# Kernel tuning notes

Measured on AMD Instinct MI355X. Metric: run time of the kernel, lower is better.

## Reference

```python
import math
import jax, jax.numpy as jnp
from jax import lax


D_MODEL = 1024
BATCH = 16
SEQ = 2048
DEPTH = 2

N_META = 16
MLA_HEADS = 8
MLA_NOPE = 64
MLA_ROPE = 32
MLA_V = 64
MLA_Q_RANK = 256
MLA_KV_RANK = 256
ROPE_THETA = 10000.0
Q_BLOCK = 128
MASK_VALUE = -1e9
S5_WIDTH = 512
S5_GROUP = 16
S5_GROUPS = S5_WIDTH // S5_GROUP
S5_STATE = 64
S5_DT_MIN = 1e-3
S5_DT_MAX = 1e-1
HG_HEADS = 4
HG_KEY = 128
HG_VAL = 128
HG_CHUNK = 64
HG_QK = HG_HEADS * HG_KEY
HG_VW = HG_HEADS * HG_VAL
HG_F_MIN = 1e-6
N_BRANCH = 3
D_FF = -(-(8 * D_MODEL) // (3 * 256)) * 256
ALPHA = (2 * DEPTH) ** 0.25
BETA = (8 * DEPTH) ** -0.25
MLA_IN = MLA_Q_RANK + MLA_KV_RANK + MLA_ROPE
S5_IN = S5_WIDTH
HG_IN = 2 * HG_QK + 2 * HG_VW
GATE_IN = N_BRANCH * D_MODEL
D_IN = MLA_IN + S5_IN + HG_IN + GATE_IN
SPLIT_IN = [MLA_IN, MLA_IN + S5_IN, MLA_IN + S5_IN + HG_IN]


def layer_norm(x, g, b, eps=1e-5):
    xf = x.astype(jnp.float32)
    mu = jnp.mean(xf, axis=-1, keepdims=True)
    var = jnp.mean(jnp.square(xf - mu), axis=-1, keepdims=True)
    return ((xf - mu) * lax.rsqrt(var + eps) * g.astype(jnp.float32) + b.astype(jnp.float32)).astype(x.dtype)


def rms_norm(x, g, eps=1e-6):
    xf = x.astype(jnp.float32)
    return (xf * lax.rsqrt(jnp.mean(jnp.square(xf), axis=-1, keepdims=True) + eps) * g.astype(jnp.float32)).astype(x.dtype)


def rope_tables(pos):
    inv = ROPE_THETA ** (-(jnp.arange(0, MLA_ROPE, 2, dtype=jnp.float32) / MLA_ROPE))
    ang = pos.astype(jnp.float32)[..., None] * inv
    return jnp.cos(ang), jnp.sin(ang)


def apply_rope(x, cos, sin):
    x1, x2 = jnp.split(x.astype(jnp.float32), 2, axis=-1)
    return jnp.concatenate([x1 * cos - x2 * sin, x1 * sin + x2 * cos], axis=-1).astype(x.dtype)


def mla_mixer(z, cos, sin, q_norm, w_uq, kv_norm, w_ukv):
    B_, L_, _ = z.shape
    c_q, c_kv, k_r = jnp.split(z, [MLA_Q_RANK, MLA_Q_RANK + MLA_KV_RANK], axis=-1)
    q = (rms_norm(c_q, q_norm) @ w_uq).reshape(B_, L_, MLA_HEADS, MLA_NOPE + MLA_ROPE)
    q_nope, q_rope = jnp.split(q, [MLA_NOPE], axis=-1)
    q_rope = apply_rope(q_rope, cos[:, :, None, :], sin[:, :, None, :])
    kv = (rms_norm(c_kv, kv_norm) @ w_ukv).reshape(B_, L_, MLA_HEADS, MLA_NOPE + MLA_V)
    k_nope, v = jnp.split(kv, [MLA_NOPE], axis=-1)
    k_rope = apply_rope(k_r, cos, sin)
    scale = (MLA_NOPE + MLA_ROPE) ** -0.5
    key_idx = jnp.arange(L_)

    def attend(qn, qr, q_start):
        s = (jnp.einsum('bqhd,bkhd->bhqk', qn, k_nope) + jnp.einsum('bqhr,bkr->bhqk', qr, k_rope)).astype(jnp.float32) * scale
        q_idx = q_start + jnp.arange(qn.shape[1])
        s = jnp.where(key_idx[None, :] <= q_idx[:, None], s, MASK_VALUE)
        p = jax.nn.softmax(s, axis=-1).astype(v.dtype)
        return jnp.einsum('bhqk,bkhd->bqhd', p, v)

    o_meta = attend(q_nope[:, :N_META], q_rope[:, :N_META], 0).reshape(B_, N_META, MLA_HEADS * MLA_V)
    n_blk = (L_ - N_META) // Q_BLOCK

    def blocks(t):
        return t[:, N_META:].reshape((B_, n_blk, Q_BLOCK) + t.shape[2:]).swapaxes(0, 1)

    starts = N_META + Q_BLOCK * jnp.arange(n_blk, dtype=jnp.int32)
    o_real = lax.map(lambda a: attend(a[0], a[1], a[2]), (blocks(q_nope), blocks(q_rope), starts))
    o_real = o_real.swapaxes(0, 1).reshape(B_, L_ - N_META, MLA_HEADS * MLA_V)
    return jnp.concatenate([o_meta, o_real], axis=1)


def s5_mixer(u, lam_re, lam_im, log_dt, b_re, b_im, c_re, c_im, d_skip, w_glu):
    f32 = jnp.float32
    B_, L_, _ = u.shape
    lr = jnp.minimum(lam_re.astype(f32), -1e-4)
    li = lam_im.astype(f32)
    dt = jnp.exp(log_dt.astype(f32))[:, None]
    mag = jnp.exp(lr * dt)
    ab_r = mag * jnp.cos(li * dt)
    ab_i = mag * jnp.sin(li * dt)
    den = lr * lr + li * li
    nr = ab_r - 1.0
    coef_r = ((nr * lr + ab_i * li) / den)[..., None]
    coef_i = ((ab_i * lr - nr * li) / den)[..., None]
    bb_r = coef_r * b_re.astype(f32) - coef_i * b_im.astype(f32)
    bb_i = coef_r * b_im.astype(f32) + coef_i * b_re.astype(f32)
    uf = u.astype(f32)
    ug = uf.reshape(B_, L_, S5_GROUPS, S5_GROUP)
    bu_r = jnp.einsum('blgc,gnc->blgn', ug, bb_r)
    bu_i = jnp.einsum('blgc,gnc->blgn', ug, bb_i)
    a_r = jnp.broadcast_to(ab_r[None, None], (1, L_, S5_GROUPS, S5_STATE))
    a_i = jnp.broadcast_to(ab_i[None, None], (1, L_, S5_GROUPS, S5_STATE))

    def combine(e1, e2):
        a1r, a1i, b1r, b1i = e1
        a2r, a2i, b2r, b2i = e2
        return (a2r * a1r - a2i * a1i, a2r * a1i + a2i * a1r,
                a2r * b1r - a2i * b1i + b2r, a2r * b1i + a2i * b1r + b2i)

    _, _, x_r, x_i = lax.associative_scan(combine, (a_r, a_i, bu_r, bu_i), axis=1)
    y = jnp.einsum('blgn,gcn->blgc', x_r, c_re.astype(f32)) - jnp.einsum('blgn,gcn->blgc', x_i, c_im.astype(f32))
    y = y.reshape(B_, L_, S5_WIDTH) + d_skip.astype(f32) * uf
    y = jax.nn.gelu(y)
    y = y * jax.nn.sigmoid(y @ w_glu.astype(f32))
    return y.astype(u.dtype)


def hgrn2_chunk(state, q, k, v, log_f):
    cum = jnp.cumsum(log_f, axis=2)
    n = q.shape[2]
    causal = jnp.tril(jnp.ones((n, n), dtype=bool))[None, None, :, :, None]
    rel = cum[:, :, :, None, :] - cum[:, :, None, :, :]
    decay = jnp.where(causal, jnp.exp(jnp.minimum(rel, 0.0)), 0.0)
    scores = jnp.einsum('bhtk,bhsk,bhtsk->bhts', q, k, decay)
    out = jnp.einsum('bhts,bhsv->bhtv', scores, v) + jnp.einsum('bhtk,bhkv->bhtv', q * jnp.exp(cum), state)
    last = cum[:, :, -1:, :]
    new_state = jnp.exp(last[:, :, 0, :, None]) * state + jnp.einsum('bhsk,bhsv->bhkv', k * jnp.exp(last - cum), v)
    return new_state, out


def hgrn2_mixer(z, lb, out_norm):
    f32 = jnp.float32
    B_, L_, _ = z.shape
    q, zf, v, g = jnp.split(z.astype(f32), [HG_QK, 2 * HG_QK, 2 * HG_QK + HG_VW], axis=-1)
    lb = lb.astype(f32)
    f = lb + (1.0 - lb) * jax.nn.sigmoid(zf)
    log_f = jnp.log(jnp.maximum(f, HG_F_MIN))
    k = (1.0 - lb) * jax.nn.sigmoid(-zf)

    def heads(t, d):
        return t.reshape(B_, L_, HG_HEADS, d).transpose(0, 2, 1, 3)

    q, k, log_f, v = heads(q, HG_KEY), heads(k, HG_KEY), heads(log_f, HG_KEY), heads(v, HG_VAL)
    s0 = jnp.zeros((B_, HG_HEADS, HG_KEY, HG_VAL), f32)
    s_meta, o_meta = hgrn2_chunk(s0, q[:, :, :N_META], k[:, :, :N_META], v[:, :, :N_META], log_f[:, :, :N_META])
    n_chunks = (L_ - N_META) // HG_CHUNK

    def to_chunks(t):
        return t[:, :, N_META:].reshape(B_, HG_HEADS, n_chunks, HG_CHUNK, t.shape[-1]).transpose(2, 0, 1, 3, 4)

    def step(s, xs):
        return hgrn2_chunk(s, xs[0], xs[1], xs[2], xs[3])

    _, o_real = lax.scan(step, s_meta, (to_chunks(q), to_chunks(k), to_chunks(v), to_chunks(log_f)))
    o_real = o_real.transpose(1, 2, 0, 3, 4).reshape(B_, HG_HEADS, L_ - N_META, HG_VAL)
    o = jnp.concatenate([o_meta, o_real], axis=2).transpose(0, 2, 1, 3)
    o = rms_norm(o, out_norm.reshape(HG_HEADS, HG_VAL))
    return (o.reshape(B_, L_, HG_VW) * jax.nn.silu(g)).astype(z.dtype)


def setup_inputs(seed: int = 0) -> dict:
    key = jax.random.key(seed)
    ks = iter(jax.random.split(key, 40))
    f32 = jnp.float32

    def nrm(shape, scale):
        return scale * jax.random.normal(next(ks), shape, f32)

    def gain(shape):
        return 1.0 + nrm(shape, 0.02)

    L = DEPTH
    x = nrm((BATCH, SEQ, D_MODEL), 1.0)
    positions = jnp.broadcast_to(jnp.arange(SEQ, dtype=jnp.int32)[None], (BATCH, SEQ))
    meta_tokens = nrm((N_META, D_MODEL), 1.0)
    ln_in_g = gain((D_MODEL,))
    ln_in_b = nrm((D_MODEL,), 0.02)
    w_in = nrm((L, D_MODEL, D_IN), D_MODEL ** -0.5)
    mla_q_norm = gain((L, MLA_Q_RANK))
    mla_w_uq = nrm((L, MLA_Q_RANK, MLA_HEADS * (MLA_NOPE + MLA_ROPE)), MLA_Q_RANK ** -0.5)
    mla_kv_norm = gain((L, MLA_KV_RANK))
    mla_w_ukv = nrm((L, MLA_KV_RANK, MLA_HEADS * (MLA_NOPE + MLA_V)), MLA_KV_RANK ** -0.5)
    s5_lam_re = -0.5 + nrm((L, S5_GROUPS, S5_STATE), 0.01)
    s5_lam_im = jnp.pi * jnp.arange(S5_STATE, dtype=f32)[None, None, :] + nrm((L, S5_GROUPS, S5_STATE), 0.01)
    s5_log_dt = jax.random.uniform(next(ks), (L, S5_GROUPS), f32, math.log(S5_DT_MIN), math.log(S5_DT_MAX))
    s5_b_re = nrm((L, S5_GROUPS, S5_STATE, S5_GROUP), (2 * S5_GROUP) ** -0.5)
    s5_b_im = nrm((L, S5_GROUPS, S5_STATE, S5_GROUP), (2 * S5_GROUP) ** -0.5)
    s5_c_re = nrm((L, S5_GROUPS, S5_GROUP, S5_STATE), S5_STATE ** -0.5)
    s5_c_im = nrm((L, S5_GROUPS, S5_GROUP, S5_STATE), S5_STATE ** -0.5)
    s5_d = nrm((L, S5_WIDTH), 1.0)
    s5_w_glu = nrm((L, S5_WIDTH, S5_WIDTH), S5_WIDTH ** -0.5)
    hg_lb_logits = nrm((L, HG_QK), 0.1)
    hg_out_norm = gain((L, HG_VW))
    w_br_mla = nrm((L, MLA_HEADS * MLA_V, D_MODEL), BETA * (MLA_HEADS * MLA_V) ** -0.5)
    w_br_s5 = nrm((L, S5_WIDTH, D_MODEL), BETA * S5_WIDTH ** -0.5)
    w_br_hg = nrm((L, HG_VW, D_MODEL), BETA * HG_VW ** -0.5)
    w_out = nrm((L, D_MODEL, D_MODEL), BETA * D_MODEL ** -0.5)
    ln1_g = gain((L, D_MODEL))
    ln1_b = nrm((L, D_MODEL), 0.02)
    w_ffn_gate = nrm((L, D_MODEL, D_FF), D_MODEL ** -0.5)
    w_ffn_up = nrm((L, D_MODEL, D_FF), D_MODEL ** -0.5)
    w_ffn_down = nrm((L, D_FF, D_MODEL), BETA * D_FF ** -0.5)
    ln2_g = gain((L, D_MODEL))
    ln2_b = nrm((L, D_MODEL), 0.02)
    return {'x': x, 'positions': positions, 'meta_tokens': meta_tokens,
            'ln_in_g': ln_in_g, 'ln_in_b': ln_in_b, 'w_in': w_in,
            'mla_q_norm': mla_q_norm, 'mla_w_uq': mla_w_uq, 'mla_kv_norm': mla_kv_norm, 'mla_w_ukv': mla_w_ukv,
            's5_lam_re': s5_lam_re, 's5_lam_im': s5_lam_im, 's5_log_dt': s5_log_dt,
            's5_b_re': s5_b_re, 's5_b_im': s5_b_im, 's5_c_re': s5_c_re, 's5_c_im': s5_c_im,
            's5_d': s5_d, 's5_w_glu': s5_w_glu,
# ... rest of the reference not shown
```

## Files before the change

### kernel.hip

```cpp
#include <hip/hip_runtime.h>
#include <hip/hip_cooperative_groups.h>
#include <cstdint>
#include <cstdio>
namespace cg = cooperative_groups;
#ifndef DBL_C
#define DBL_C 0
#endif
#ifndef DBL_HG
#define DBL_HG 0
#endif
#ifndef PH_PRO
#define PH_PRO 1
#endif
#ifndef PH_A
#define PH_A 1
#endif
#ifndef PH_B
#define PH_B 1
#endif
#ifndef PH_C
#define PH_C 1
#endif
#ifndef PH_D
#define PH_D 1
// ... 315 lines not shown
                f32x4 rs0, rs1;
#pragma unroll
                for (int e = 0; e < 4; ++e) { rs0[e] = rsqrtf(ssq[T + col + e] * (1.f / 256.f) + 1e-6f); rs1[e] = rsqrtf(ssq[T + col + 4 + e] * (1.f / 256.f) + 1e-6f); }
#pragma unroll
                for (int ai = 0; ai < 2; ++ai)
#pragma unroll
                    for (int m = 0; m < 4; ++m) { const int r = EPI_ROWS(ai, m);
                        *(u32x4*)(vt + ((size_t)r * VTP + col)) = pack8(acc[ai][bj][m][0] * rs0, acc[ai][bj][m][1] * rs1); }
            }
        } else {
            const int g = u.pm / 9, rt = u.pm - g * 9;
#pragma unroll
            for (int ai = 0; ai < 2; ++ai)
#pragma unroll
                for (int m = 0; m < 4; ++m) {
                    const int R = rt * 256 + ai * 128 + wr * 64 + m * 16 + fr;
                    if (R < LSEQ) { float* p = ebuf + ((size_t)(g * LSEQ + R) * 128 + wc * 32 + 8 * fq);
                        *(f32x4*)p = acc[ai][0][m][0]; *(f32x4*)(p + 4) = acc[ai][0][m][1]; }
                }
        }
    }
};
struct SchedB {
    const char* A; const char* B; int lda, ldb, nt, tag, G, c;
    DI bool next(int i, GUnit& u) const {
        const int L = i * G + c; u.tag = tag;
        if (tag == 0) { if (L >= 387) return false; u.pm = L / 3; u.pn = L % 3; u.a = A + (size_t)u.pm * 256 * 512 * 2; u.b = B + (size_t)u.pn * 256 * 256 * 2; return true; }
        if (L >= 258) return false;
        if (tag == 1) { u.pm = L / 2; u.pn = L % 2; u.a = A + (size_t)u.pm * 256 * 512 * 2; u.b = B + (size_t)u.pn * 256 * 256 * 2; return true; }
        u.pm = L % 2; u.pn = L / 2; u.a = A + (size_t)u.pm * 256 * 256 * 2; u.b = B + (size_t)u.pn * 256 * 512 * 2; return true;
    }
};

struct EpiS5Y {
    bf16_t* yg;
    DI void operator()(const f32x4 (&acc)[2][2][4][2], const GUnit& u, int wr, int wc, int fr, int fq) const {
        const int g = u.pm / 9, rt = u.pm - g * 9;
#pragma unroll
        for (int ai = 0; ai < 2; ++ai)
#pragma unroll
            for (int m = 0; m < 4; ++m) {
                const int R = rt * 256 + ai * 128 + wr * 64 + m * 16 + fr;
                if (R < LSEQ) {
                    const int b = R / NCHK, chunk = R - b * NCHK;
#pragma unroll
                    for (int bj = 0; bj < 2; ++bj) {
                        const int col = bj * 128 + wc * 32 + 8 * fq, t = col >> 4, co = col & 15;
                        f32x4 v0 = acc[ai][bj][m][0], v1 = acc[ai][bj][m][1];
#pragma unroll
                        for (int e = 0; e < 4; ++e) { v0[e] = gelu_tanh(v0[e]); v1[e] = gelu_tanh(v1[e]); }
                        *(u32x4*)(yg + ((size_t)(b * LSEQ + chunk * 16 + t) * 512 + g * 16 + co)) = pack8(v0, v1);
                    }
                }
            }
    }
};
struct SchedS5 {
    const char* ug; const char* mat; int lda, ldb, nt, tag, G, c;
    DI bool next(int i, GUnit& u) const {
        const int L = i * G + c; if (L >= 288) return false;
        const int g = L / 9, rt = L - g * 9; u.tag = tag; u.pm = L; u.pn = 0;
        u.a = ug + ((size_t)g * SROWS + rt * 256) * 384 * 2; u.b = mat + (size_t)g * 256 * ldb * 2; return true;
    }
};

struct EpiGlu {
    const bf16_t* yg; bf16_t* out;
    DI void operator()(const f32x4 (&acc)[2][2][4][2], const GUnit& u, int wr, int wc, int fr, int fq) const {
#pragma unroll
        for (int ai = 0; ai < 2; ++ai)
#pragma unroll
            for (int m = 0; m < 4; ++m) { const int r = EPI_ROWS(ai, m);
#pragma unroll
                for (int bj = 0; bj < 2; ++bj) { const size_t off = (size_t)r * 512 + EPI_COL(bj);
                    const u32x4 y = *(const u32x4*)(yg + off); const f32x4 a0 = acc[ai][bj][m][0], a1 = acc[ai][bj][m][1];
                    f32x4 v0, v1;
                    v0[0] = bflo(y.x) * sigm(a0[0]); v0[1] = bfhi(y.x) * sigm(a0[1]); v0[2] = bflo(y.y) * sigm(a0[2]); v0[3] = bfhi(y.y) * sigm(a0[3]);
                    v1[0] = bflo(y.z) * sigm(a1[0]); v1[1] = bfhi(y.z) * sigm(a1[1]); v1[2] = bflo(y.w) * sigm(a1[2]); v1[3] = bfhi(y.w) * sigm(a1[3]);
                    *(u32x4*)(out + off) = pack8(v0, v1); } }
    }
};

struct EpiF {
    bf16_t* gateb; bf16_t* mixed; const float* st; const float* cs; const float* bw;
    DI void operator()(const f32x4 (&acc)[2][2][4][2], const GUnit& u, int wr, int wc, int fr, int fq) const {
        const int j = u.tag;
        CV4 cvv[2]; if (st && (j & 1) == 0) { cvv[0] = cv_load(cs, bw, (j >> 1) * 1024 + EPI_COL(0)); cvv[1] = cv_load(cs, bw, (j >> 1) * 1024 + EPI_COL(1)); }
#pragma unroll
        for (int ai = 0; ai < 2; ++ai)
#pragma unroll
            for (int m = 0; m < 4; ++m) { const int r = EPI_ROWS(ai, m);
                float mu = 0.f, rs = 1.f; if (st && (j & 1) == 0) ln_stats(st, r, mu, rs);
#pragma unroll
                for (int bj = 0; bj < 2; ++bj) { const size_t off = (size_t)r * 1024 + EPI_COL(bj);
                    f32x4 a0 = acc[ai][bj][m][0], a1 = acc[ai][bj][m][1];
                    if ((j & 1) == 0) {
                        if (st) ln_fix2(a0, a1, mu, rs, cvv[bj]);
#pragma unroll
                        for (int e = 0; e < 4; ++e) { a0[e] = sigm(a0[e]); a1[e] = sigm(a1[e]); }
                        *(u32x4*)(gateb + off) = pack8(a0, a1);
                    } else {
                        const u32x4 gt = *(const u32x4*)(gateb + off);
                        a0[0] *= bflo(gt.x); a0[1] *= bfhi(gt.x); a0[2] *= bflo(gt.y); a0[3] *= bfhi(gt.y);
                        a1[0] *= bflo(gt.z); a1[1] *= bfhi(gt.z); a1[2] *= bflo(gt.w); a1[3] *= bfhi(gt.w);
                        if (j > 1) { const u32x4 mx = *(const u32x4*)(mixed + off);
                            a0[0] += bflo(mx.x); a0[1] += bfhi(mx.x); a0[2] += bflo(mx.y); a0[3] += bfhi(mx.y);
                            a1[0] += bflo(mx.z); a1[1] += bfhi(mx.z); a1[2] += bflo(mx.w); a1[3] += bfhi(mx.w); }
                        *(u32x4*)(mixed + off) = pack8(a0, a1);
                    } } }
    }
};
struct SchedF {
    const char* A; const char* B; int lda, ldb, nt, j, G, c;
    DI bool next(int i, GUnit& u) const {
        const int tI = i * G + c; if (tI >= 516) return false;
        u.pm = tI >> 2; u.pn = tI & 3; u.tag = j;
        u.a = A + (size_t)u.pm * 256 * lda * 2; u.b = B + (size_t)u.pn * 256 * ldb * 2; return true;
    }
};

struct EpiRes {
    float* hres; bf16_t* hbf; const float* st_in; const float* g_in; const float* b_in; float* st_out;
    DI void operator()(const f32x4 (&acc)[2][2][4][2], const GUnit& u, int wr, int wc, int fr, int fq) const {
        CV4 gb[2]; if (st_in) { gb[0] = cv_load(g_in, b_in, EPI_COL(0)); gb[1] = cv_load(g_in, b_in, EPI_COL(1)); }
#pragma unroll
        for (int ai = 0; ai < 2; ++ai)
#pragma unroll
            for (int m = 0; m < 4; ++m) { const int r = EPI_ROWS(ai, m);
                float mu = 0.f, rs = 1.f; if (st_in) ln_stats(st_in, r, mu, rs);
                float a1 = 0.f, a2 = 0.f;
#pragma unroll
                for (int bj = 0; bj < 2; ++bj) { const int col = EPI_COL(bj); float* p = hres + (size_t)r * 1024 + col;
                    f32x4 h0 = *(const f32x4*)p, h1 = *(const f32x4*)(p + 4);
                    if (st_in) { h0 = (h0 - mu) * rs * gb[bj].c0 + gb[bj].b0; h1 = (h1 - mu) * rs * gb[bj].c1 + gb[bj].b1; }
                    const f32x4 r0 = h0 * ALPHA + acc[ai][bj][m][0], r1 = h1 * ALPHA + acc[ai][bj][m][1];
                    *(f32x4*)p = r0; *(f32x4*)(p + 4) = r1;
                    *(u32x4*)(hbf + (size_t)r * 1024 + col) = pack8(r0, r1);
                    a1 += (r0[0] + r0[1]) + (r0[2] + r0[3]) + (r1[0] + r1[1]) + (r1[2] + r1[3]);
                    a2 += (r0[0] * r0[0] + r0[1] * r0[1]) + (r0[2] * r0[2] + r0[3] * r0[3]) + (r1[0] * r1[0] + r1[1] * r1[1]) + (r1[2] * r1[2] + r1[3] * r1[3]); }
                a1 += __shfl_xor(a1, 16); a1 += __shfl_xor(a1, 32); a2 += __shfl_xor(a2, 16); a2 += __shfl_xor(a2, 32);
                if (fq == 0) { atomicAdd(st_out + (size_t)r * 2, a1); atomicAdd(st_out + (size_t)r * 2 + 1, a2); } }
    }
};
struct EpiFfn1 {
    bf16_t* hff; const float* st; const float* cs; const float* bw;
    DI void operator()(const f32x4 (&acc)[2][2][4][2], const GUnit& u, int wr, int wc, int fr, int fq) const {
        const CV4 cvg = cv_load(cs, bw, EPI_COL(0)), cvu = cv_load(cs, bw, EPI_COL(1));
#pragma unroll
        for (int ai = 0; ai < 2; ++ai)
#pragma unroll
            for (int m = 0; m < 4; ++m) { const int r = EPI_ROWS(ai, m);
                f32x4 v0, v1; f32x4 g0 = acc[ai][0][m][0], g1 = acc[ai][0][m][1], u0 = acc[ai][1][m][0], u1 = acc[ai][1][m][1];
                { float mu, rs; ln_stats(st, r, mu, rs); ln_fix2(g0, g1, mu, rs, cvg); ln_fix2(u0, u1, mu, rs, cvu); }
#pragma unroll
                for (int e = 0; e < 4; ++e) { v0[e] = g0[e] * sigm(g0[e]) * u0[e]; v1[e] = g1[e] * sigm(g1[e]) * u1[e]; }
                *(u32x4*)(hff + ((size_t)r * DFF + u.pn * 128 + wc * 32 + 8 * fq)) = pack8(v0, v1); }
    }
};

template <class F> DI void tconv(bf16_t* dst, int N, int K, int gtid_, int gthreads, F f) {
    const int gtid = blockIdx.x * 512 + otid(); gthreads = ogrid() * 512;
    const int kb8 = K / 8; const long total = (long)N * kb8;
    for (long idx = gtid; idx < total; idx += gthreads) {
        const int n = (int)(idx % N), kb = (int)(idx / N);
        float v[8];
#pragma unroll
        for (int i = 0; i < 8; ++i) v[i] = f(n, kb * 8 + i);
        u32x4 w; w.x = pk2(v[0], v[1]); w.y = pk2(v[2], v[3]); w.z = pk2(v[4], v[5]); w.w = pk2(v[6], v[7]);
        *(u32x4*)(dst + ((size_t)n * K + kb * 8)) = w;
    }
}

template <class F> DI void colvec(float* cs, float* bw, int N, int K, const float* g, const float* b, LAS unsigned char* lds, F f) {
    LAS float* red = (LAS float*)lds;
    const int tid = otid(), nn = tid & 31, ks = tid >> 5, G = ogrid(), kper = K >> 4;
    for (int task = blockIdx.x; task * 32 < N; task += G) {
        const int n = task * 32 + nn; float a = 0.f, c = 0.f;
#pragma unroll 8
        for (int kk = 0; kk < kper; ++kk) { const int k = ks * kper + kk; const float w = f(n, k); a += bflo(pk2(w * g[k], 0.f)); c += b[k] * w; }
        __syncthreads();
        red[(ks * 32 + nn) * 2] = a; red[(ks * 32 + nn) * 2 + 1] = c;
        __syncthreads();
        if (tid < 32) { float sa = 0.f, sc = 0.f;
#pragma unroll
            for (int j = 0; j < 16; ++j) { sa += red[(j * 32 + tid) * 2]; sc += red[(j * 32 + tid) * 2 + 1]; }
            cs[task * 32 + tid] = sa; bw[task * 32 + tid] = sc; }
    }
    __syncthreads();
}
DI void convert_weights(KP p, int l, int part, LAS unsigned char* lds) {
    const int gtid = 0, gthreads = 0;
    p = kp_launder(p);
    unsigned char* ws = p->ws; float* cv = (float*)(ws + O_COLV);
    if (part == 0) {
    { const float* w = (const float*)p->in[5] + (size_t)l * 1024 * 6176; const float* g2 = (const float*)p->in[30] + (l - 1) * 1024; const float* b2 = (const float*)p->in[31] + (l - 1) * 1024; const bool fold = l > 0;
      auto fin = [=](int n, int k) -> float { const int src = n < 512 ? 544 + n : (n < 2560 ? 1056 + (n - 512) : (n < 3104 ? n - 2560 : -1)); return src < 0 ? 0.f : w[(size_t)k * 6176 + src]; };
      auto fgate = [=](int n, int k) -> float { return w[(size_t)k * 6176 + 3104 + n]; };
      tconv((bf16_t*)(ws + W_WIN), 3328, 1024, gtid, gthreads, [=](int n, int k) -> float { const float v = fin(n, k); return fold ? v * g2[k] : v; });
      tconv((bf16_t*)(ws + W_WGATE), 3072, 1024, gtid, gthreads, [=](int n, int k) -> float { const float v = fgate(n, k); return fold ? v * g2[k] : v; });
      if (fold) { colvec(cv + CV_IN, cv + CV_IN + 3328, 3328, 1024, g2, b2, lds, fin); colvec(cv + CV_GATE, cv + CV_GATE + 3072, 3072, 1024, g2, b2, lds, fgate); } }
    { const float* w = (const float*)p->in[7] + (size_t)l * 256 * 768; const float* g = (const float*)p->in[6] + l * 256;
      tconv((bf16_t*)(ws + W_WUQ), 768, 256, gtid, gthreads, [=](int n, int k) -> float { return w[(size_t)k * 768 + n] * g[k] * QSCALE; }); }
    { const float* w = (const float*)p->in[9] + (size_t)l * 256 * 1024; const float* g = (const float*)p->in[8] + l * 256;
      tconv((bf16_t*)(ws + W_WK), 512, 256, gtid, gthreads, [=](int n, int k) -> float { return w[(size_t)k * 1024 + (n >> 6) * 128 + (n & 63)] * g[k]; });
      tconv((bf16_t*)(ws + W_WV), 512, 256, gtid, gthreads, [=](int n, int k) -> float { return w[(size_t)k * 1024 + (n >> 6) * 128 + 64 + (n & 63)] * g[k]; }); }
    { const float* w = (const float*)p->in[18] + (size_t)l * 512 * 512;
      tconv((bf16_t*)(ws + W_WGLU), 512, 512, gtid, gthreads, [=](int n, int k) -> float { return w[(size_t)k * 512 + n]; }); }
#pragma unroll
    for (int br = 0; br < 3; ++br) { const float* w = (const float*)p->in[21 + br] + (size_t)l * 512 * 1024;
      tconv((bf16_t*)(ws + W_WBR) + (size_t)br * 1024 * 512, 1024, 512, gtid, gthreads, [=](int n, int k) -> float { return w[(size_t)k * 1024 + n]; }); }
    { const float* w = (const float*)p->in[24] + (size_t)l * 1024 * 1024;
      tconv((bf16_t*)(ws + W_WOUT), 1024, 1024, gtid, gthreads, [=](int n, int k) -> float { return w[(size_t)k * 1024 + n]; }); }
    } else {
    { const float* wg = (const float*)p->in[27] + (size_t)l * 1024 * DFF; const float* wu = (const float*)p->in[28] + (size_t)l * 1024 * DFF; const float* g1 = (const float*)p->in[25] + l * 1024; const float* b1 = (const float*)p->in[26] + l * 1024;
      auto fgu = [=](int n, int k) -> float { const int pn = n >> 8, r = n & 255; return r < 128 ? wg[(size_t)k * DFF + pn * 128 + r] : wu[(size_t)k * DFF + pn * 128 + r - 128]; };
      tconv((bf16_t*)(ws + W_WGU), 5632, 1024, gtid, gthreads, [=](int n, int k) -> float { return fgu(n, k) * g1[k]; });
      colvec(cv + CV_GU, cv + CV_GU + 5632, 5632, 1024, g1, b1, lds, fgu); }
    { const float* w = (const float*)p->in[29] + (size_t)l * DFF * 1024;
      tconv((bf16_t*)(ws + W_WD), 1024, DFF, gtid, gthreads, [=](int n, int k) -> float { return w[(size_t)k * 1024 + n]; }); }
    }
}

DI void s5_build(KP p, int l, int g, LAS unsigned char* lds) {
    p = kp_launder(p);
    LAS float* PT = (LAS float*)lds;
    LAS float* BB = PT + 64 * 17 * 2;
    LAS float* KT = BB + 64 * 16 * 2;
    const int tid = otid();
    const float* lam_re = (const float*)p->in[10] + (size_t)(l * 32 + g) * 64;
    const float* lam_im = (const float*)p->in[11] + (size_t)(l * 32 + g) * 64;
    const float dt = expf(((const float*)p->in[12])[l * 32 + g]);
    const float* b_re = (const float*)p->in[13] + (size_t)(l * 32 + g) * 64 * 16;
    const float* b_im = (const float*)p->in[14] + (size_t)(l * 32 + g) * 64 * 16;
    const float* c_re = (const float*)p->in[15] + (size_t)(l * 32 + g) * 16 * 64;
    const float* c_im = (const float*)p->in[16] + (size_t)(l * 32 + g) * 16 * 64;
    const float* dsk = (const float*)p->in[17] + (size_t)l * 512 + g * 16;
    __syncthreads();
    for (int idx = tid; idx < 64 * 17; idx += 512) {
        const int n = idx / 17, tau = idx - n * 17;
        const float lr = fminf(lam_re[n], -1e-4f), li = lam_im[n];
        const float mag = expf(lr * dt * (float)tau); float s, c; sincosf(li * dt * (float)tau, &s, &c);
        PT[idx * 2] = mag * c; PT[idx * 2 + 1] = mag * s;
    }
    for (int idx = tid; idx < 64 * 16; idx += 512) {
        const int n = idx >> 4;
        const float lr = fminf(lam_re[n], -1e-4f), li = lam_im[n];
        const float mag = expf(lr * dt); float s, c; sincosf(li * dt, &s, &c);
        const float abr = mag * c, abi = mag * s, den = lr * lr + li * li, nr = abr - 1.f;
        const float cr = (nr * lr + abi * li) / den, ci = (abi * lr - nr * li) / den;
        const float br = b_re[idx], bi = b_im[idx];
        BB[idx * 2] = cr * br - ci * bi; BB[idx * 2 + 1] = cr * bi + ci * br;
    }
    __syncthreads();
    for (int idx = tid; idx < 4096; idx += 512) {
        const int tau = idx >> 8, co = (idx >> 4) & 15, ci = idx & 15;
        float acc = 0.f;
        for (int n = 0; n < 64; ++n) {
            const float pr = PT[(n * 17 + tau) * 2], pi = PT[(n * 17 + tau) * 2 + 1], br = BB[(n * 16 + ci) * 2], bi = BB[(n * 16 + ci) * 2 + 1];
            const float xr = pr * br - pi * bi, xi = pr * bi + pi * br;
            acc += c_re[co * 64 + n] * xr - c_im[co * 64 + n] * xi;
        }
        KT[idx] = acc;
    }
    __syncthreads();
    bf16_t* mb = (bf16_t*)(p->ws + W_MB) + (size_t)g * 256 * 256;
    bf16_t* md = (bf16_t*)(p->ws + W_MD) + (size_t)g * 256 * 384;
    for (int idx = tid; idx < 256 * 256; idx += 512) {
        const int col = idx >> 8, k = idx & 255, s = k >> 4, c = k & 15; float v = 0.f;
        if (col < 128) { const int n = col & 63; const float pr = PT[(n * 17 + 15 - s) * 2], pi = PT[(n * 17 + 15 - s) * 2 + 1], br = BB[(n * 16 + c) * 2], bi = BB[(n * 16 + c) * 2 + 1];
            v = col < 64 ? pr * br - pi * bi : pr * bi + pi * br; }
        mb[idx] = f2bf(v);
    }
    for (int idx = tid; idx < 256 * 384; idx += 512) {
        const int row = idx / 384, k = idx - row * 384, t = row >> 4, co = row & 15; float v;
        if (k < 256) { const int s = k >> 4, ci = k & 15; v = s <= t ? KT[((t - s) * 16 + co) * 16 + ci] : 0.f; if (s == t && ci == co) v += dsk[co]; }
        else { const int n = (k - 256) & 63; const float pr = PT[(n * 17 + t + 1) * 2], pi = PT[(n * 17 + t + 1) * 2 + 1], cr = c_re[co * 64 + n], ci = c_im[co * 64 + n];
            v = k < 320 ? cr * pr - ci * pi : -(cr * pi + ci * pr); }
        md[idx] = f2bf(v);
    }
    if (tid < 64) { float* a16 = (float*)(p->ws + W_A16) + (size_t)g * 128; a16[tid * 2] = PT[(tid * 17 + 16) * 2]; a16[tid * 2 + 1] = PT[(tid * 17 + 16) * 2 + 1]; }
    __syncthreads();
}

DI void ln_rows(KP p, int mode, const float* gam, const float* bet, int gwave_, int nwaves, int lane_) {
    p = kp_launder(p);
    const int tid_ = otid(), lane = tid_ & 63, gwave = blockIdx.x * 8 + __builtin_amdgcn_readfirstlane(tid_ >> 6); nwaves = ogrid() * 8;
    float* hres = (float*)(p->ws + O_HRES); bf16_t* hbf = (bf16_t*)(p->ws + O_HBF);
    for (int r = gwave; r < T; r += nwaves) {
        const int b = r / LSEQ, tt = r - b * LSEQ;
        const float* src;
        if (mode == 0) src = tt < 16 ? (const float*)p->in[2] + (size_t)tt * 1024 : (const float*)p->in[0] + ((size_t)b * 2048 + tt - 16) * 1024;
        else src = hres + (size_t)r * 1024;
        if (mode == 2 && tt < 16) continue;
        f32x4 v[4]; float s = 0.f;
#pragma unroll
        for (int i = 0; i < 4; ++i) { v[i] = *(const f32x4*)(src + i * 256 + lane * 4); s += v[i][0] + v[i][1] + v[i][2] + v[i][3]; }
#pragma unroll
        for (int o = 1; o < 64; o <<= 1) s += __shfl_xor(s, o);
        const float mu = s * (1.f / 1024.f); float q = 0.f;
#pragma unroll
        for (int i = 0; i < 4; ++i) { const f32x4 d = v[i] - mu; q += d[0] * d[0] + d[1] * d[1] + d[2] * d[2] + d[3] * d[3]; }
#pragma unroll
        for (int o = 1; o < 64; o <<= 1) q += __shfl_xor(q, o);
        const float rstd = rsqrtf(q * (1.f / 1024.f) + 1e-5f);
#pragma unroll
        for (int i = 0; i < 4; ++i) {
            const int c = i * 256 + lane * 4;
            const f32x4 o = (v[i] - mu) * rstd * *(const f32x4*)(gam + c) + *(const f32x4*)(bet + c);
            if (mode == 2) *(f32x4*)(p->out + ((size_t)b * 2048 + tt - 16) * 1024 + c) = o;
            else { *(f32x4*)(hres + (size_t)r * 1024 + c) = o; u32x2 w; w.x = pk2(o[0], o[1]); w.y = pk2(o[2], o[3]); *(u32x2*)(hbf + (size_t)r * 1024 + c) = w; }
        }
    }
}

constexpr int AT_KP = 104, AT_VP = 36, AT_BUF = 32 * AT_KP * 2 + 64 * AT_VP * 2;
DI void attn_softmax_pv(f32x16& S, f32x16& O0, f32x16& O1, float& mrun, float& lsum, const bf16x8 (&vf)[2][2]) {
    float mx = S[0];
#pragma unroll
    for (int r = 1; r < 16; ++r) mx = fmaxf(mx, S[r]);
    mx = fmaxf(mx, __shfl_xor(mx, 32));
    const float mnew = fmaxf(mrun, mx);
    float ps = 0.f;
#pragma unroll
    for (int r = 0; r < 16; ++r) { S[r] = __builtin_amdgcn_exp2f(S[r] - mnew); ps += S[r]; }
    if (__builtin_amdgcn_ballot_w64(mnew > mrun) != 0ull) {
        const float alpha = __builtin_amdgcn_exp2f(mrun - mnew);
        lsum *= alpha;
#pragma unroll
        for (int i = 0; i < 16; ++i) { O0[i] *= alpha; O1[i] *= alpha; }
    }
    mrun = mnew; lsum += ps;
#pragma unroll
    for (int kk = 0; kk < 2; ++kk) {
        u32x4 w; w.x = pk2(S[8 * kk], S[8 * kk + 1]); w.y = pk2(S[8 * kk + 2], S[8 * kk + 3]); w.z = pk2(S[8 * kk + 4], S[8 * kk + 5]); w.w = pk2(S[8 * kk + 6], S[8 * kk + 7]);
        const bf16x8 pf = __builtin_bit_cast(bf16x8, w);
        O0 = __builtin_amdgcn_mfma_f32_32x32x16_bf16(vf[0][kk], pf, O0, 0, 0, 0);
        O1 = __builtin_amdgcn_mfma_f32_32x32x16_bf16(vf[1][kk], pf, O1, 0, 0, 0);
    }
}
DI void attn_store(bf16_t* oo, size_t tokq, int h, int half, const f32x16& O0, const f32x16& O1, float inv) {
#pragma unroll
    for (int blk = 0; blk < 4; ++blk) {
        u32x2 w0, w1;
        w0.x = pk2(O0[4 * blk] * inv, O0[4 * blk + 1] * inv); w0.y = pk2(O0[4 * blk + 2] * inv, O0[4 * blk + 3] * inv);
        w1.x = pk2(O1[4 * blk] * inv, O1[4 * blk + 1] * inv); w1.y = pk2(O1[4 * blk + 2] * inv, O1[4 * blk + 3] * inv);
        *(u32x2*)(oo + tokq * 512 + h * 64 + 8 * blk + 4 * half) = w0;
        *(u32x2*)(oo + tokq * 512 + h * 64 + 32 + 8 * blk + 4 * half) = w1;
    }
}
DI void attention_phase(KP p, LAS unsigned char* lds) {
    p = kp_launder(p);
    const int tid = otid(), lane = tid & 63, wid = __builtin_amdgcn_readfirstlane(tid >> 6);
    const bf16_t* qa = (const bf16_t*)((unsigned char*)p->out + X_QA);
    const bf16_t* ka = (const bf16_t*)(p->ws + O_KA); const bf16_t* kr = (const bf16_t*)(p->ws + O_KR); const bf16_t* vt = (const bf16_t*)(p->ws + O_VT);
    bf16_t* oo = (bf16_t*)(p->ws + O_O);
    const int G = ogrid(), l31 = lane & 31, half = lane >> 5;
    const bool c0k = tid < 384; const int c0 = c0k ? tid : tid - 384, c1 = tid + 128;
    for (int it = 0; it * G < 1024; ++it) {
        const int u = it * G + blockIdx.x;
        if (u >= 1024) break;
        const int bh = u & 127, pp = u >> 7, b = bh >> 3, h = bh & 7;
        const int j = (0x46315720 >> (4 * pp)) & 7;
        const int ktmax = 8 * j + 8, dkt = 8 * j + wid + 1;
// ... 327 lines not shown
    __syncthreads();
}

#define XB_TMO      128
#define XB_XCNT(j)  (256  + 64 * (j))
#define XB_XSUB(j)  (1280 + 64 * (j))
#define XB_XGEN(j)  (2304 + 64 * (j))
#define XB_TOP      3328
#define XB_TOPGEN   3392
#define XCD_BAR_WORDS 3456
#define XB_SPIN_CAP (1u << 18)

__device__ __forceinline__ unsigned xb_ld(unsigned* p)              { return __hip_atomic_load(p, __ATOMIC_RELAXED, __HIP_MEMORY_SCOPE_AGENT); }
__device__ __forceinline__ unsigned xb_add(unsigned* p, unsigned v) { return __hip_atomic_fetch_add(p, v, __ATOMIC_RELAXED, __HIP_MEMORY_SCOPE_AGENT); }
__device__ __forceinline__ unsigned xb_xcc_id() { return (unsigned)__builtin_amdgcn_s_getreg((3 << 11) | 20) & 0xFu; }
#define XB_SPIN(cond, bar) do { unsigned _sp = 0; while (cond) { __builtin_amdgcn_s_sleep(1); \
    if ((++_sp & 255u) == 0u) { if (xb_ld(&(bar)[XB_TMO])) break; if (_sp > XB_SPIN_CAP) { atomicAdd(&(bar)[XB_TMO], 1u); break; } } } } while (0)

struct XcdBarrier {
    unsigned* bar; unsigned x;
    volatile LAS unsigned* st;
};

__device__ __forceinline__ XcdBarrier xcd_barrier_post(unsigned* bar, volatile LAS unsigned* st) {
    XcdBarrier b; b.bar = bar; b.x = xb_xcc_id(); b.st = st;
    if (threadIdx.x == 0) (void)xb_add(&bar[XB_XCNT(b.x)], 1u);
    return b;
}
__device__ __forceinline__ void xcd_barrier_complete(unsigned* bar, unsigned x, unsigned& nloc, unsigned& nx) {
    const unsigned G = gridDim.x * gridDim.y * gridDim.z;
    unsigned sum, cnt, mine, sp = 0u;
    for (;;) {
        sum = 0u; cnt = 0u; mine = 0u;
#pragma unroll
        for (unsigned j = 0; j < 16; ++j) { const unsigned c = xb_ld(&bar[XB_XCNT(j)]); sum += c; cnt += (c > 0u) ? 1u : 0u; mine = (j == x) ? c : mine; }
        if (sum == G) break;
        __builtin_amdgcn_s_sleep(1);
        if ((++sp & 255u) == 0u) { if (xb_ld(&bar[XB_TMO])) break; if (sp > XB_SPIN_CAP) { atomicAdd(&bar[XB_TMO], 1u); break; } }
    }
    nloc = mine > 0u ? mine : 1u; nx = cnt > 0u ? cnt : 1u;
}

__device__ __forceinline__ void xcd_barrier(const XcdBarrier& b) {
    asm volatile("s_waitcnt vmcnt(0)" ::: "memory");
    __syncthreads();
    if (threadIdx.x == 0) {
        unsigned* bar = b.bar;
        __builtin_amdgcn_s_waitcnt(0);
        unsigned nloc = b.st[0], nx = b.st[1];
        if (nloc == 0u) { xcd_barrier_complete(bar, b.x, nloc, nx); b.st[0] = nloc; b.st[1] = nx; }
        const unsigned old = xb_add(&bar[XB_XSUB(b.x)], 1u);
        const unsigned gen = old / nloc;
        if (old + 1u == (gen + 1u) * nloc) {
            __builtin_amdgcn_fence(__ATOMIC_RELEASE, "agent");
            asm volatile("s_waitcnt vmcnt(0)" ::: "memory");
            const unsigned og = xb_add(&bar[XB_TOP], 1u);
            const unsigned tg = og / nx;
            if (og + 1u == (tg + 1u) * nx) xb_add(&bar[XB_TOPGEN], 1u);
            else XB_SPIN(xb_ld(&bar[XB_TOPGEN]) == tg, bar);
            __builtin_amdgcn_fence(__ATOMIC_ACQUIRE, "agent");
            xb_add(&bar[XB_XGEN(b.x)], 1u);
            asm volatile("s_waitcnt vmcnt(0)" ::: "memory");
        } else {
            XB_SPIN(xb_ld(&bar[XB_XGEN(b.x)]) == gen, bar);
            __builtin_amdgcn_fence(__ATOMIC_ACQUIRE, "agent");
            asm volatile("s_waitcnt vmcnt(0)" ::: "memory");
        }
    }
    __syncthreads();
}


__global__ void __launch_bounds__(512, 2) fwd_megakernel(Params p_args) {
    KP p = kparams();
    extern __shared__ __attribute__((aligned(16))) unsigned char smem[];
    LAS unsigned char* lds = (LAS unsigned char*)smem;
    cg::grid_group grid = cg::this_grid();
    const int tid = threadIdx.x, wid = __builtin_amdgcn_readfirstlane(tid >> 6), lane = tid & 63;
    const int G = gridDim.x, c = blockIdx.x, gtid = c * 512 + tid, gthreads = G * 512, gwave = c * 8 + wid, nwaves = G * 8;
    unsigned char* ws = p->ws; unsigned char* xo = (unsigned char*)p->out;
    float* hres = (float*)(ws + O_HRES); float* ssq = (float*)(ws + O_SSQ);
    const float* cosT = (const float*)(ws + O_COS); const float* sinT = (const float*)(ws + O_SIN);

    if (c == 0) for (int i = tid; i < XCD_BAR_WORDS; i += 512) __hip_atomic_store((unsigned*)(p->ws + O_BAR) + i, 0u, __ATOMIC_RELAXED, __HIP_MEMORY_SCOPE_AGENT);
    if (tid < 2) ((volatile LAS unsigned*)(lds + LDS_BARST))[tid] = 0u;
#if PH_PRO
    convert_weights(p, 0, 0, lds);
    convert_weights(p, 0, 1, lds);
    if (c >= G - 32) s5_build(p, 0, c - (G - 32), lds);
#endif
    ln_rows(p, 0, (const float*)p->in[3], (const float*)p->in[4], gwave, nwaves, lane);
    for (int idx = c * 512 + otid(); idx < T * 16; idx += ogrid() * 512) {
        const int r = idx >> 4, i = idx & 15, b = r / LSEQ, tt = r - b * LSEQ;
        const int pos = tt < 16 ? tt : ((const int*)p->in[1])[b * 2048 + tt - 16] + 16;
        const float inv = expf(-(float)i * (1.f / 16.f) * 9.210340371976184f);
        float s, cc; sincosf((float)pos * inv, &s, &cc);
        ((float*)(ws + O_COS))[idx] = cc; ((float*)(ws + O_SIN))[idx] = s;
    }
    for (int idx = c * 512 + otid(); idx < 2 * T; idx += ogrid() * 512) ssq[idx] = 0.f;
    for (int idx = c * 512 + otid(); idx < 8 * T; idx += ogrid() * 512) ((float*)(ws + O_STATS))[idx] = 0.f;
    grid.sync();
    const XcdBarrier xbar = xcd_barrier_post((unsigned*)(p->ws + O_BAR), (volatile LAS unsigned*)(lds + LDS_BARST));
#define WSP unsigned char* ws = kp_launder(p)->ws; unsigned char* xo = (unsigned char*)kp_launder(p)->out; (void)xo;
#define STATS(slot) ((float*)(ws + O_STATS) + (size_t)(slot) * T * 2)
#define COLV(off) ((const float*)(ws + O_COLV) + (off))

    for (int l = 0; l < 2; ++l) {
        { WSP
          pg8::SchedGrid S{(const char*)(ws + O_HBF), (const char*)(ws + W_WIN), 1024, 1024, 16, 129, 13, ogrid(), obid()};
          EpiA E{(bf16_t*)(xo + X_UG), (bf16_t*)(ws + O_ZHG), (bf16_t*)(ws + O_CQKV), (bf16_t*)(ws + O_KR), (float*)(ws + O_SSQ), (const float*)(ws + O_COS), (const float*)(ws + O_SIN),
                 l > 0 ? STATS(2 * l - 1) : (const float*)nullptr, COLV(CV_IN), COLV(CV_IN + 3328)};
          pg8::gemm_phase(lds, S, E);
          if (l == 1) convert_weights(p, 1, 1, lds); }
        xcd_barrier(xbar);
        { WSP
          EpiB E{(bf16_t*)(xo + X_QA), (bf16_t*)(ws + O_KA), (bf16_t*)(ws + O_VT), (float*)(ws + O_EBUF), (const float*)(ws + O_SSQ), (const float*)(ws + O_COS), (const float*)(ws + O_SIN)};
          pg8::gemm_phase(lds, SchedB{(const char*)(ws + O_CQKV), (const char*)(ws + W_WUQ), 512, 256, 4, 0, ogrid(), obid()}, E);
          pg8::gemm_phase(lds, SchedB{(const char*)(ws + O_CQKV) + 512, (const char*)(ws + W_WK), 512, 256, 4, 1, ogrid(), obid()}, E);
          pg8::gemm_phase(lds, SchedB{(const char*)(ws + W_WV), (const char*)(ws + O_CQKV) + 512, 256, 512, 4, 2, ogrid(), obid()}, E);
          pg8::gemm_phase(lds, SchedS5{(const char*)(xo + X_UG), (const char*)(ws + W_MB), 384, 256, 4, 3, ogrid(), obid()}, E); }
        xcd_barrier(xbar);
        if (otid() < 128) s5_scan(p, 0, G * 128);
        attention_phase(p, lds);
        { float* ssq = (float*)(kp_launder(p)->ws + O_SSQ); for (int idx = obid() * 512 + otid(); idx < 2 * T; idx += ogrid() * 512) ssq[idx] = 0.f; }
        xcd_barrier(xbar);
        { WSP
          pg8::gemm_phase(lds, SchedS5{(const char*)(xo + X_UG), (const char*)(ws + W_MD), 384, 384, 6, 0, ogrid(), obid()}, EpiS5Y{(bf16_t*)(ws + O_YGELU)}); }
        hg1_phase(p, l, lds);
        xcd_barrier(xbar);
        { WSP
          pg8::SchedGrid S{(const char*)(ws + O_YGELU), (const char*)(ws + W_WGLU), 512, 512, 8, 129, 2, ogrid(), obid()};
          pg8::gemm_phase(lds, S, EpiGlu{(const bf16_t*)(ws + O_YGELU), (bf16_t*)(ws + O_S5OUT)}); }
        hg2_phase(p, gtid, gthreads);
        xcd_barrier(xbar);
        hg3_phase(p, l, lds);
        xcd_barrier(xbar);
        { WSP
          EpiF E{(bf16_t*)(ws + O_GATEB), (bf16_t*)(ws + O_MIXED), l > 0 ? STATS(2 * l - 1) : (const float*)nullptr, COLV(CV_GATE), COLV(CV_GATE + 3072)};
          const char* brp[3] = {(const char*)(ws + O_O), (const char*)(ws + O_S5OUT), (const char*)(ws + O_HGOUT)};
#pragma unroll
          for (int br = 0; br < 3; ++br) {
              pg8::gemm_phase(lds, SchedF{(const char*)(ws + O_HBF), (const char*)(ws + W_WGATE) + (size_t)br * 1024 * 1024 * 2, 1024, 1024, 16, 2 * br, ogrid(), obid()}, E);
              pg8::gemm_phase(lds, SchedF{brp[br], (const char*)(ws + W_WBR) + (size_t)br * 1024 * 512 * 2, 512, 512, 8, 2 * br + 1, ogrid(), obid()}, E);
          } }
        xcd_barrier(xbar);
        { WSP
          pg8::SchedGrid S{(const char*)(ws + O_MIXED), (const char*)(ws + W_WOUT), 1024, 1024, 16, 129, 4, ogrid(), obid()};
          EpiRes E{(float*)(ws + O_HRES), (bf16_t*)(ws + O_HBF), l > 0 ? STATS(2 * l - 1) : (const float*)nullptr, (const float*)kp_launder(p)->in[30] + (l - 1) * 1024, (const float*)kp_launder(p)->in[31] + (l - 1) * 1024, STATS(2 * l)};
          pg8::gemm_phase(lds, S, E); }
        xcd_barrier(xbar);
        { WSP
          pg8::SchedGrid S{(const char*)(ws + O_HBF), (const char*)(ws + W_WGU), 1024, 1024, 16, 129, 22, ogrid(), obid()};
          pg8::gemm_phase(lds, S, EpiFfn1{(bf16_t*)(ws + O_HFF), STATS(2 * l), COLV(CV_GU), COLV(CV_GU + 5632)});
          if (l == 0) { convert_weights(p, 1, 0, lds); if (obid() >= ogrid() - 32) s5_build(p, 1, obid() - (ogrid() - 32), lds); } }
        xcd_barrier(xbar);
        { WSP
          pg8::SchedGrid S{(const char*)(ws + O_HFF), (const char*)(ws + W_WD), DFF, DFF, 44, 129, 4, ogrid(), obid()};
          EpiRes E{(float*)(ws + O_HRES), (bf16_t*)(ws + O_HBF), STATS(2 * l), (const float*)kp_launder(p)->in[25] + l * 1024, (const float*)kp_launder(p)->in[26] + l * 1024, STATS(2 * l + 1)};
          pg8::gemm_phase(lds, S, E); }
        xcd_barrier(xbar);
    }
    ln_rows(p, 2, (const float*)p->in[30] + 1024, (const float*)p->in[31] + 1024, gwave, nwaves, lane);
}

extern "C" void kernel_launch(void* const* d_in, const int* in_sizes, int n_in, void* d_out, int out_size, void* d_ws, size_t ws_size, hipStream_t stream) {
    static int grid_blocks = 0;
    if (!grid_blocks) {
        int dev = 0, cus = 0, per_cu = 0;
        hipGetDevice(&dev);
        hipDeviceGetAttribute(&cus, hipDeviceAttributeMultiprocessorCount, dev);
        hipFuncSetAttribute((const void*)fwd_megakernel, hipFuncAttributeMaxDynamicSharedMemorySize, LDS_BYTES);
        hipOccupancyMaxActiveBlocksPerMultiprocessor(&per_cu, (const void*)fwd_megakernel, 512, LDS_BYTES);
        if (per_cu < 1) per_cu = 1;
        if (per_cu > 1) per_cu = 1;
        grid_blocks = cus * per_cu;
        if (ws_size < O_WSEND) fprintf(stderr, "kernel_launch: workspace too small: %zu < %zu\n", ws_size, (size_t)O_WSEND);
    }
    Params p{};
    for (int i = 0; i < 32; ++i) p.in[i] = d_in[i];
    p.out = (float*)d_out; p.ws = (unsigned char*)d_ws;
    void* args[] = {&p};
    hipError_t e = hipLaunchCooperativeKernel((const void*)fwd_megakernel, dim3(grid_blocks), dim3(512), args, LDS_BYTES, stream);
    if (e != hipSuccess) fprintf(stderr, "cooperative launch failed: %s (grid %d)\n", hipGetErrorString(e), grid_blocks);
}
```

Measured before the change: 4.874 ms.

## Split S5 build across all blocks and serialise gate-GEMM tail tiles with flags

```diff
diff --git a/kernel.hip b/kernel.hip
--- a/kernel.hip
+++ b/kernel.hip
@@ -421,9 +421,14 @@
 };
 
 struct EpiF {
-    bf16_t* gateb; bf16_t* mixed; const float* st; const float* cs; const float* bw;
+    bf16_t* gateb; bf16_t* mixed; const float* st; const float* cs; const float* bw; unsigned* flags; unsigned base;
     DI void operator()(const f32x4 (&acc)[2][2][4][2], const GUnit& u, int wr, int wc, int fr, int fq) const {
-        const int j = u.tag;
+        const int j = u.tag & 7; const bool tail = (u.tag & 8) != 0;
+        if (tail && j > 0) {
+            unsigned* f = flags + 64 * u.pn; const unsigned need = base + 8u * (unsigned)j; unsigned sp = 0;
+            while (__hip_atomic_load(f, __ATOMIC_RELAXED, __HIP_MEMORY_SCOPE_AGENT) < need && ++sp < (1u << 22)) __builtin_amdgcn_s_sleep(1);
+            __builtin_amdgcn_fence(__ATOMIC_ACQUIRE, "agent");
+        }
         CV4 cvv[2]; if (st && (j & 1) == 0) { cvv[0] = cv_load(cs, bw, (j >> 1) * 1024 + EPI_COL(0)); cvv[1] = cv_load(cs, bw, (j >> 1) * 1024 + EPI_COL(1)); }
 #pragma unroll
         for (int ai = 0; ai < 2; ++ai)
@@ -447,13 +452,16 @@
                             a1[0] += bflo(mx.z); a1[1] += bfhi(mx.z); a1[2] += bflo(mx.w); a1[3] += bfhi(mx.w); }
                         *(u32x4*)(mixed + off) = pack8(a0, a1);
                     } } }
+        if (tail) { asm volatile("s_waitcnt vmcnt(0)" ::: "memory"); __builtin_amdgcn_fence(__ATOMIC_RELEASE, "agent"); asm volatile("s_waitcnt vmcnt(0)" ::: "memory");
+            if ((otid() & 63) == 0) __hip_atomic_fetch_add(flags + 64 * u.pn, 1u, __ATOMIC_RELAXED, __HIP_MEMORY_SCOPE_AGENT); }
     }
 };
 struct SchedF {
     const char* A; const char* B; int lda, ldb, nt, j, G, c;
     DI bool next(int i, GUnit& u) const {
-        const int tI = i * G + c; if (tI >= 516) return false;
-        u.pm = tI >> 2; u.pn = tI & 3; u.tag = j;
+        int tI = i * G + c; u.tag = j;
+        if (tI >= 512) { const int t = c - 4 * j; if (i * G >= 512 + G || t < 0 || t >= 4 || (i > 0 && (i - 1) * G + c >= 512)) return false; tI = 512 + t; u.tag = j | 8; }
+        u.pm = tI >> 2; u.pn = tI & 3;
         u.a = A + (size_t)u.pm * 256 * lda * 2; u.b = B + (size_t)u.pn * 256 * ldb * 2; return true;
     }
 };
@@ -560,64 +568,66 @@
     }
 }
 
-DI void s5_build(KP p, int l, int g, LAS unsigned char* lds) {
+DI void s5_build(KP p, int l, LAS unsigned char* lds) {
     p = kp_launder(p);
     LAS float* PT = (LAS float*)lds;
     LAS float* BB = PT + 64 * 17 * 2;
     LAS float* KT = BB + 64 * 16 * 2;
-    const int tid = otid();
-    const float* lam_re = (const float*)p->in[10] + (size_t)(l * 32 + g) * 64;
-    const float* lam_im = (const float*)p->in[11] + (size_t)(l * 32 + g) * 64;
-    const float dt = expf(((const float*)p->in[12])[l * 32 + g]);
-    const float* b_re = (const float*)p->in[13] + (size_t)(l * 32 + g) * 64 * 16;
-    const float* b_im = (const float*)p->in[14] + (size_t)(l * 32 + g) * 64 * 16;
-    const float* c_re = (const float*)p->in[15] + (size_t)(l * 32 + g) * 16 * 64;
-    const float* c_im = (const float*)p->in[16] + (size_t)(l * 32 + g) * 16 * 64;
-    const float* dsk = (const float*)p->in[17] + (size_t)l * 512 + g * 16;
-    __syncthreads();
-    for (int idx = tid; idx < 64 * 17; idx += 512) {
-        const int n = idx / 17, tau = idx - n * 17;
-        const float lr = fminf(lam_re[n], -1e-4f), li = lam_im[n];
-        const float mag = expf(lr * dt * (float)tau); float s, c; sincosf(li * dt * (float)tau, &s, &c);
-        PT[idx * 2] = mag * c; PT[idx * 2 + 1] = mag * s;
-    }
-    for (int idx = tid; idx < 64 * 16; idx += 512) {
-        const int n = idx >> 4;
-        const float lr = fminf(lam_re[n], -1e-4f), li = lam_im[n];
-        const float mag = expf(lr * dt); float s, c; sincosf(li * dt, &s, &c);
-        const float abr = mag * c, abi = mag * s, den = lr * lr + li * li, nr = abr - 1.f;
-        const float cr = (nr * lr + abi * li) / den, ci = (abi * lr - nr * li) / den;
-        const float br = b_re[idx], bi = b_im[idx];
-        BB[idx * 2] = cr * br - ci * bi; BB[idx * 2 + 1] = cr * bi + ci * br;
-    }
-    __syncthreads();
-    for (int idx = tid; idx < 4096; idx += 512) {
-        const int tau = idx >> 8, co = (idx >> 4) & 15, ci = idx & 15;
-        float acc = 0.f;
-        for (int n = 0; n < 64; ++n) {
-            const float pr = PT[(n * 17 + tau) * 2], pi = PT[(n * 17 + tau) * 2 + 1], br = BB[(n * 16 + ci) * 2], bi = BB[(n * 16 + ci) * 2 + 1];
-            const float xr = pr * br - pi * bi, xi = pr * bi + pi * br;
-            acc += c_re[co * 64 + n] * xr - c_im[co * 64 + n] * xi;
-        }
-        KT[idx] = acc;
-    }
-    __syncthreads();
-    bf16_t* mb = (bf16_t*)(p->ws + W_MB) + (size_t)g * 256 * 256;
-    bf16_t* md = (bf16_t*)(p->ws + W_MD) + (size_t)g * 256 * 384;
-    for (int idx = tid; idx < 256 * 256; idx += 512) {
-        const int col = idx >> 8, k = idx & 255, s = k >> 4, c = k & 15; float v = 0.f;
-        if (col < 128) { const int n = col & 63; const float pr = PT[(n * 17 + 15 - s) * 2], pi = PT[(n * 17 + 15 - s) * 2 + 1], br = BB[(n * 16 + c) * 2], bi = BB[(n * 16 + c) * 2 + 1];
-            v = col < 64 ? pr * br - pi * bi : pr * bi + pi * br; }
-        mb[idx] = f2bf(v);
-    }
-    for (int idx = tid; idx < 256 * 384; idx += 512) {
-        const int row = idx / 384, k = idx - row * 384, t = row >> 4, co = row & 15; float v;
-        if (k < 256) { const int s = k >> 4, ci = k & 15; v = s <= t ? KT[((t - s) * 16 + co) * 16 + ci] : 0.f; if (s == t && ci == co) v += dsk[co]; }
-        else { const int n = (k - 256) & 63; const float pr = PT[(n * 17 + t + 1) * 2], pi = PT[(n * 17 + t + 1) * 2 + 1], cr = c_re[co * 64 + n], ci = c_im[co * 64 + n];
-            v = k < 320 ? cr * pr - ci * pi : -(cr * pi + ci * pr); }
-        md[idx] = f2bf(v);
-    }
-    if (tid < 64) { float* a16 = (float*)(p->ws + W_A16) + (size_t)g * 128; a16[tid * 2] = PT[(tid * 17 + 16) * 2]; a16[tid * 2 + 1] = PT[(tid * 17 + 16) * 2 + 1]; }
+    const int tid = otid(), G = ogrid();
+    for (int job = blockIdx.x; job < 256; job += G) {
+        const int g = job >> 3, part = job & 7;
+        const float* lam_re = (const float*)p->in[10] + (size_t)(l * 32 + g) * 64;
+        const float* lam_im = (const float*)p->in[11] + (size_t)(l * 32 + g) * 64;
+        const float dt = expf(((const float*)p->in[12])[l * 32 + g]);
+        const float* b_re = (const float*)p->in[13] + (size_t)(l * 32 + g) * 64 * 16;
+        const float* b_im = (const float*)p->in[14] + (size_t)(l * 32 + g) * 64 * 16;
+        const float* c_re = (const float*)p->in[15] + (size_t)(l * 32 + g) * 16 * 64;
+        const float* c_im = (const float*)p->in[16] + (size_t)(l * 32 + g) * 16 * 64;
+        const float* dsk = (const float*)p->in[17] + (size_t)l * 512 + g * 16;
+        __syncthreads();
+        for (int idx = tid; idx < 64 * 17; idx += 512) {
+            const int n = idx / 17, tau = idx - n * 17;
+            const float lr = fminf(lam_re[n], -1e-4f), li = lam_im[n];
+            const float mag = expf(lr * dt * (float)tau); float sn, cn; sincosf(li * dt * (float)tau, &sn, &cn);
+            PT[idx * 2] = mag * cn; PT[idx * 2 + 1] = mag * sn;
+        }
+        for (int idx = tid; idx < 64 * 16; idx += 512) {
+            const int n = idx >> 4;
+            const float lr = fminf(lam_re[n], -1e-4f), li = lam_im[n];
+            const float mag = expf(lr * dt); float sn, cn; sincosf(li * dt, &sn, &cn);
+            const float abr = mag * cn, abi = mag * sn, den = lr * lr + li * li, nr = abr - 1.f;
+            const float cr = (nr * lr + abi * li) / den, ci = (abi * lr - nr * li) / den;
+            const float br = b_re[idx], bi = b_im[idx];
+            BB[idx * 2] = cr * br - ci * bi; BB[idx * 2 + 1] = cr * bi + ci * br;
+        }
+        __syncthreads();
+        { const int tau = tid >> 5, coi = (tid >> 4) & 1, ci = tid & 15, co = 2 * part + coi;
+          float acc = 0.f;
+#pragma unroll 8
+          for (int n = 0; n < 64; ++n) {
+              const float pr = PT[(n * 17 + tau) * 2], pi = PT[(n * 17 + tau) * 2 + 1], br = BB[(n * 16 + ci) * 2], bi = BB[(n * 16 + ci) * 2 + 1];
+              const float xr = pr * br - pi * bi, xi = pr * bi + pi * br;
+              acc += c_re[co * 64 + n] * xr - c_im[co * 64 + n] * xi;
+          }
+          KT[tid] = acc; }
+        __syncthreads();
+        bf16_t* mb = (bf16_t*)(p->ws + W_MB) + (size_t)g * 256 * 256;
+        bf16_t* md = (bf16_t*)(p->ws + W_MD) + (size_t)g * 256 * 384;
+        for (int idx = tid; idx < 32 * 256; idx += 512) {
+            const int col = 32 * part + (idx >> 8), k = idx & 255, sx = k >> 4, cx = k & 15; float v = 0.f;
+            if (col < 128) { const int n = col & 63; const float pr = PT[(n * 17 + 15 - sx) * 2], pi = PT[(n * 17 + 15 - sx) * 2 + 1], br = BB[(n * 16 + cx) * 2], bi = BB[(n * 16 + cx) * 2 + 1];
+                v = col < 64 ? pr * br - pi * bi : pr * bi + pi * br; }
+            mb[(size_t)col * 256 + k] = f2bf(v);
+        }
+        for (int idx = tid; idx < 32 * 384; idx += 512) {
+            const int rr = idx / 384, k = idx - rr * 384, t = rr >> 1, coi = rr & 1, co = 2 * part + coi; float v;
+            if (k < 256) { const int sx = k >> 4, ci = k & 15; v = sx <= t ? KT[((t - sx) * 2 + coi) * 16 + ci] : 0.f; if (sx == t && ci == co) v += dsk[co]; }
+            else { const int n = (k - 256) & 63; const float pr = PT[(n * 17 + t + 1) * 2], pi = PT[(n * 17 + t + 1) * 2 + 1], cr = c_re[co * 64 + n], ci = c_im[co * 64 + n];
+                v = k < 320 ? cr * pr - ci * pi : -(cr * pi + ci * pr); }
+            md[(size_t)(t * 16 + co) * 384 + k] = f2bf(v);
+        }
+        if (part == 0 && tid < 64) { float* a16 = (float*)(p->ws + W_A16) + (size_t)g * 128; a16[tid * 2] = PT[(tid * 17 + 16) * 2]; a16[tid * 2 + 1] = PT[(tid * 17 + 16) * 2 + 1]; }
+    }
     __syncthreads();
 }
 
@@ -1111,12 +1121,12 @@
     float* hres = (float*)(ws + O_HRES); float* ssq = (float*)(ws + O_SSQ);
     const float* cosT = (const float*)(ws + O_COS); const float* sinT = (const float*)(ws + O_SIN);
 
-    if (c == 0) for (int i = tid; i < XCD_BAR_WORDS; i += 512) __hip_atomic_store((unsigned*)(p->ws + O_BAR) + i, 0u, __ATOMIC_RELAXED, __HIP_MEMORY_SCOPE_AGENT);
+    if (c == 0) for (int i = tid; i < 4096; i += 512) __hip_atomic_store((unsigned*)(p->ws + O_BAR) + i, 0u, __ATOMIC_RELAXED, __HIP_MEMORY_SCOPE_AGENT);
     if (tid < 2) ((volatile LAS unsigned*)(lds + LDS_BARST))[tid] = 0u;
 #if PH_PRO
     convert_weights(p, 0, 0, lds);
     convert_weights(p, 0, 1, lds);
-    if (c >= G - 32) s5_build(p, 0, c - (G - 32), lds);
+    s5_build(p, 0, lds);
 #endif
     ln_rows(p, 0, (const float*)p->in[3], (const float*)p->in[4], gwave, nwaves, lane);
     for (int idx = c * 512 + otid(); idx < T * 16; idx += ogrid() * 512) {
@@ -1165,7 +1175,7 @@
         hg3_phase(p, l, lds);
         xcd_barrier(xbar);
         { WSP
-          EpiF E{(bf16_t*)(ws + O_GATEB), (bf16_t*)(ws + O_MIXED), l > 0 ? STATS(2 * l - 1) : (const float*)nullptr, COLV(CV_GATE), COLV(CV_GATE + 3072)};
+          EpiF E{(bf16_t*)(ws + O_GATEB), (bf16_t*)(ws + O_MIXED), l > 0 ? STATS(2 * l - 1) : (const float*)nullptr, COLV(CV_GATE), COLV(CV_GATE + 3072), (unsigned*)(ws + O_BAR) + 3520, 48u * (unsigned)l};
           const char* brp[3] = {(const char*)(ws + O_O), (const char*)(ws + O_S5OUT), (const char*)(ws + O_HGOUT)};
 #pragma unroll
           for (int br = 0; br < 3; ++br) {
@@ -1181,7 +1191,7 @@
         { WSP
           pg8::SchedGrid S{(const char*)(ws + O_HBF), (const char*)(ws + W_WGU), 1024, 1024, 16, 129, 22, ogrid(), obid()};
           pg8::gemm_phase(lds, S, EpiFfn1{(bf16_t*)(ws + O_HFF), STATS(2 * l), COLV(CV_GU), COLV(CV_GU + 5632)});
-          if (l == 0) { convert_weights(p, 1, 0, lds); if (obid() >= ogrid() - 32) s5_build(p, 1, obid() - (ogrid() - 32), lds); } }
+          if (l == 0) { convert_weights(p, 1, 0, lds); s5_build(p, 1, lds); } }
         xcd_barrier(xbar);
         { WSP
           pg8::SchedGrid S{(const char*)(ws + O_HFF), (const char*)(ws + W_WD), DFF, DFF, 44, 129, 4, ogrid(), obid()};
```

Result: faster. 4.654 ms (-4.5%).
